# Kernel optimization log

Measured on AMD Instinct MI355X. Metric: run time of the kernel, lower is better.

## Reference

```python
"""One inference step (1 trunk layer) of a hybrid diffusion / flow-matching backbone.

Layer (shared by context and latent tokens, adaLN-modulated):
  x += 0.5 * gate1 * SwiGLU1(mod(rmsnorm(x)))                     (macaron half-step FFN)
  h  = mod(rmsnorm(x)); [p | q | k | v | gate logits] = h @ w_in  (single combined projection)
  A  = PoolMixer(p) @ w_br_pool   (4 channel groups, centred mean over 2/4/8/16 positions minus token)
  B  = Attn(q, k, v) @ w_br_att   (context: dense over context keys; latent: 2-D neighbourhood
                                   attention 8x16 + relative bias, plus all context keys in one softmax)
  x += gate2 * ((sig_A * A + sig_B * B) @ w_out)
  x += 0.5 * gate3 * SwiGLU2(mod(rmsnorm(x)))                     (macaron half-step FFN)

Inputs:
  x_prompt (BATCH, SEQ, D_MODEL)            context tokens of new requests
  x_sample (DEC_BATCH, DEC_SEQ, D_MODEL)    noisy latent tokens (grid, GRID_W columns)
  cache_k, cache_v (DEC_BATCH, DEPTH, PAST_LEN, N_HEADS, HEAD_DIM)  cached context keys / values
  c (DEC_BATCH, D_MODEL)                    conditioning vectors of the denoising requests
  c_ctx (D_MODEL,)                          learned constant conditioning for context tokens
  weights (leading DEPTH dim)
Returns the tuple (y_prompt, y_sample, new_k, new_v):
  y_prompt (BATCH, SEQ, D_MODEL)
  y_sample (DEC_BATCH, DEC_SEQ, D_MODEL)
  new_k, new_v (BATCH, DEPTH, SEQ, N_HEADS, HEAD_DIM)  context keys (QK-normed) / values
"""
import math
import jax, jax.numpy as jnp
from jax import lax

D_MODEL = 1024
BATCH = 32
SEQ = 256
DEPTH = 1
DEC_BATCH = 4
DEC_SEQ = 2048
PAST_LEN = 512

GRID_W = 64
N_HEADS = 8
HEAD_DIM = 64
D_ATT = N_HEADS * HEAD_DIM
N_POOL_GROUPS = 4
POOL_WINDOWS = (2, 4, 8, 16)
D_POOL = 512
POOL_GROUP_DIM = D_POOL // N_POOL_GROUPS
N_BRANCHES = 2
D_IN = D_POOL + 3 * D_ATT + N_BRANCHES * D_MODEL
D_FF = 2816
NA_KH = 8
NA_KW = 16
Q_BLOCK = 128
N_MOD = 9
EPS = 1e-6
NEG = -1e30


def rms_norm(x, g):
    xf = x.astype(jnp.float32)
    y = xf * lax.rsqrt(jnp.mean(xf * xf, axis=-1, keepdims=True) + EPS)
    return (y * g.astype(jnp.float32)).astype(x.dtype)


def adaln_params(cond, w_ada, b_ada):
    m = jax.nn.silu(cond) @ w_ada + b_ada
    m = m.reshape(-1, 1, N_MOD, D_MODEL)
    return [m[:, :, i] for i in range(N_MOD)]


def modulate(h, shift, scale):
    return h * (1.0 + scale) + shift


def swiglu(h, w_gu, w_dn):
    a, u = jnp.split(h @ w_gu, 2, axis=-1)
    return (jax.nn.silu(a) * u) @ w_dn


def pool_mixer(p, w_pool, pool_scale):
    B, L, _ = p.shape
    pg = p.reshape(B, L, N_POOL_GROUPS, POOL_GROUP_DIM)
    cs = jnp.cumsum(pg.astype(jnp.float32), axis=1)
    cs = jnp.concatenate([jnp.zeros_like(cs[:, :1]), cs], axis=1)
    t = jnp.arange(L)
    means = []
    for g, w in enumerate(POOL_WINDOWS):
        lo = jnp.clip(t - w // 2, 0, L)
        hi = jnp.clip(t + w // 2, 0, L)
        s = cs[:, hi, g] - cs[:, lo, g]
        means.append(s / (hi - lo).astype(jnp.float32)[None, :, None])
    mean = jnp.stack(means, axis=2)
    d = (mean - pg.astype(jnp.float32)).astype(p.dtype)
    y = jnp.einsum('blgc,gcd->blgd', d, w_pool)
    return y.reshape(B, L, D_POOL) * pool_scale


def context_attention(q, k, v):
    B, P, H, d = q.shape
    scale = 1.0 / math.sqrt(HEAD_DIM)
    qb = q.reshape(B, P // Q_BLOCK, Q_BLOCK, H, d).transpose(1, 0, 2, 3, 4)

    def one_block(q_blk):
        s = jnp.einsum('bqhd,bkhd->bhqk', q_blk, k).astype(jnp.float32) * scale
        pr = jax.nn.softmax(s, axis=-1).astype(v.dtype)
        return jnp.einsum('bhqk,bkhd->bqhd', pr, v)

    o = lax.map(one_block, qb)
    return o.transpose(1, 0, 2, 3, 4).reshape(B, P, H * d)


def latent_attention(q, k, v, k_ctx, v_ctx, rpb):
    B, L, H, d = q.shape
    rows = L // GRID_W
    kh = min(NA_KH, rows)
    scale = 1.0 / math.sqrt(HEAD_DIM)
    qg = q.reshape(B, rows, GRID_W, H, d)
    kg = k.reshape(B, rows, GRID_W, H, d)
    vg = v.reshape(B, rows, GRID_W, H, d)
    r = jnp.arange(rows)
    r0 = jnp.clip(r - kh // 2, 0, rows - kh)
    col = jnp.arange(GRID_W)
    c0 = jnp.clip(col - NA_KW // 2, 0, GRID_W - NA_KW)
    col_ok = (col[None, :] >= c0[:, None]) & (col[None, :] < c0[:, None] + NA_KW)
    dc_idx = jnp.clip(col[None, :] - col[:, None] + NA_KW - 1, 0, 2 * NA_KW - 2)
    col_bias = rpb.astype(jnp.float32)[:, :, dc_idx]
    col_bias = jnp.where(col_ok[None, None], col_bias, NEG)

    def one_row(args):
        q_row, r_q, r_start = args
        k_win = lax.dynamic_slice_in_dim(kg, r_start, kh, axis=1)
        v_win = lax.dynamic_slice_in_dim(vg, r_start, kh, axis=1)
        dr_idx = r_start + jnp.arange(kh) - r_q + NA_KH - 1
        bias = col_bias[:, dr_idx].transpose(0, 2, 1, 3)
        s_loc = jnp.einsum('bqhd,bikhd->bhqik', q_row, k_win).astype(jnp.float32) * scale
        s_loc = (s_loc + bias[None]).reshape(B, H, GRID_W, kh * GRID_W)
        s_ctx = jnp.einsum('bqhd,bphd->bhqp', q_row, k_ctx).astype(jnp.float32) * scale
        pr = jax.nn.softmax(jnp.concatenate([s_loc, s_ctx], axis=-1), axis=-1).astype(v.dtype)
        p_loc = pr[..., :kh * GRID_W].reshape(B, H, GRID_W, kh, GRID_W)
        p_ctx = pr[..., kh * GRID_W:]
        return (jnp.einsum('bhqik,bikhd->bqhd', p_loc, v_win)
                + jnp.einsum('bhqp,bphd->bqhd', p_ctx, v_ctx))

    o = lax.map(one_row, (qg.transpose(1, 0, 2, 3, 4), r, r0))
    return o.transpose(1, 0, 2, 3, 4).reshape(B, L, H * d)


def trunk_layer(x, mod, lp, k_ctx=None, v_ctx=None):
    sh1, sc1, g1, sh2, sc2, g2, sh3, sc3, g3 = mod
    B, L, _ = x.shape
    h = modulate(rms_norm(x, lp['g_ff1']), sh1, sc1)
    x = x + 0.5 * g1 * swiglu(h, lp['w_ff1_in'], lp['w_ff1_out'])

    h = modulate(rms_norm(x, lp['g_mix']), sh2, sc2)
    proj = h @ lp['w_in']
    o1 = D_POOL
    o2 = o1 + D_ATT
    o3 = o2 + D_ATT
    o4 = o3 + D_ATT
    p = proj[..., :o1]
    q = rms_norm(proj[..., o1:o2].reshape(B, L, N_HEADS, HEAD_DIM), lp['q_gain'])
    k = rms_norm(proj[..., o2:o3].reshape(B, L, N_HEADS, HEAD_DIM), lp['k_gain'])
    v = proj[..., o3:o4].reshape(B, L, N_HEADS, HEAD_DIM)
    gates = jax.nn.sigmoid(proj[..., o4:].astype(jnp.float32)).astype(x.dtype)
    gates = gates.reshape(B, L, N_BRANCHES, D_MODEL)

    a = pool_mixer(p, lp['w_pool'], lp['pool_scale']) @ lp['w_br_pool']
    if k_ctx is None:
        att = context_attention(q, k, v)
    else:
        att = latent_attention(q, k, v, k_ctx, v_ctx, lp['rpb'])
    b = att @ lp['w_br_att']
    merged = gates[:, :, 0] * a + gates[:, :, 1] * b
    x = x + g2 * (merged @ lp['w_out'])

    h = modulate(rms_norm(x, lp['g_ff2']), sh3, sc3)
    x = x + 0.5 * g3 * swiglu(h, lp['w_ff2_in'], lp['w_ff2_out'])
    return x, k, v


def setup_inputs(seed: int = 0) -> dict:
    key = jax.random.key(seed)
    ks = jax.random.split(key, 32)
    f32 = jnp.float32

    def nrm(k, shape, scale=1.0):
        return jax.random.normal(k, shape, f32) * scale

    def gain(k, shape):
        return 1.0 + 0.1 * jax.random.normal(k, shape, f32)

    D = D_MODEL
    return {
        "x_prompt": nrm(ks[0], (BATCH, SEQ, D)),
        "x_sample": nrm(ks[1], (DEC_BATCH, DEC_SEQ, D)),
        "cache_k": nrm(ks[2], (DEC_BATCH, DEPTH, PAST_LEN, N_HEADS, HEAD_DIM)),
        "cache_v": nrm(ks[3], (DEC_BATCH, DEPTH, PAST_LEN, N_HEADS, HEAD_DIM)),
        "c": nrm(ks[4], (DEC_BATCH, D)),
        "c_ctx": nrm(ks[5], (D,)),
        "w_ada": nrm(ks[6], (DEPTH, D, N_MOD * D), D ** -0.5),
        "b_ada": nrm(ks[7], (DEPTH, N_MOD * D), 0.02),
        "g_ff1": gain(ks[8], (DEPTH, D)),
        "w_ff1_in": nrm(ks[9], (DEPTH, D, 2 * D_FF), D ** -0.5),
        "w_ff1_out": nrm(ks[10], (DEPTH, D_FF, D), D_FF ** -0.5),
        "g_mix": gain(ks[11], (DEPTH, D)),
        "w_in": nrm(ks[12], (DEPTH, D, D_IN), D ** -0.5),
        "q_gain": gain(ks[13], (DEPTH, HEAD_DIM)),
        "k_gain": gain(ks[14], (DEPTH, HEAD_DIM)),
        "w_pool": nrm(ks[15], (DEPTH, N_POOL_GROUPS, POOL_GROUP_DIM, POOL_GROUP_DIM), POOL_GROUP_DIM ** -0.5),
        "pool_scale": gain(ks[16], (DEPTH, D_POOL)),
        "rpb": nrm(ks[17], (DEPTH, N_HEADS, 2 * NA_KH - 1, 2 * NA_KW - 1), 0.1),
        "w_br_pool": nrm(ks[18], (DEPTH, D_POOL, D), D_POOL ** -0.5),
        "w_br_att": nrm(ks[19], (DEPTH, D_ATT, D), D_ATT ** -0.5),
        "w_out": nrm(ks[20], (DEPTH, D, D), D ** -0.5),
        "g_ff2": gain(ks[21], (DEPTH, D)),
        "w_ff2_in": nrm(ks[22], (DEPTH, D, 2 * D_FF), D ** -0.5),
        "w_ff2_out": nrm(ks[23], (DEPTH, D_FF, D), D_FF ** -0.5),
    }


def reference(x_prompt, x_sample, cache_k, cache_v, c, c_ctx, w_ada, b_ada, g_ff1, w_ff1_in,
              w_ff1_out, g_mix, w_in, q_gain, k_gain, w_pool, pool_scale, rpb, w_br_pool,
              w_br_att, w_out, g_ff2, w_ff2_in, w_ff2_out):
    xp = x_prompt
    xs = x_sample
    new_ks = []
    new_vs = []
    for l in range(DEPTH):
        lp = {
            'g_ff1': g_ff1[l], 'w_ff1_in': w_ff1_in[l], 'w_ff1_out': w_ff1_out[l],
            'g_mix': g_mix[l], 'w_in': w_in[l], 'q_gain': q_gain[l], 'k_gain': k_gain[l],
            'w_pool': w_pool[l], 'pool_scale': pool_scale[l], 'rpb': rpb[l],
            'w_br_pool': w_br_pool[l], 'w_br_att': w_br_att[l], 'w_out': w_out[l],
            'g_ff2': g_ff2[l], 'w_ff2_in': w_ff2_in[l], 'w_ff2_out': w_ff2_out[l],
        }
        mod_ctx = adaln_params(c_ctx, w_ada[l], b_ada[l])
        xp, k_p, v_p = trunk_layer(xp, mod_ctx, lp)
        new_ks.append(k_p)
        new_vs.append(v_p)
        mod_lat = adaln_params(c, w_ada[l], b_ada[l])
        xs, _, _ = trunk_layer(xs, mod_lat, lp, cache_k[:, l], cache_v[:, l])
    new_k = jnp.stack(new_ks, axis=1)
    new_v = jnp.stack(new_vs, axis=1)
    return (xp, xs, new_k, new_v)
```

## Files before the change

kernel.hip:

```cpp
#include <hip/hip_runtime.h>
#include <hip/hip_cooperative_groups.h>
#include <cstdio>
#include <cstdint>
namespace cg = cooperative_groups;
namespace pg8 {
#define PG8_LAS __attribute__((address_space(3)))
typedef unsigned short bf16_t;
typedef short bf16x8 __attribute__((ext_vector_type(8)));
typedef float f32x4 __attribute__((ext_vector_type(4)));
typedef unsigned u32x4 __attribute__((ext_vector_type(4)));
constexpr int BM = 256, BK = 64, HALF = 128, HTB = HALF * BK * 2  , STAGE_BYTES = 8 * HTB, NXCD = 8, WGM = 8;

__host__ __device__ __forceinline__ int lds_byte(int r, int c) { const int st = (r >> 4) * 2 + (c >> 5), rr = r & 15, cc = c & 31, ob = rr * 64 + cc * 2; return st * 1024 + (ob ^ (((ob >> 9) & 1) << 5)); }
__host__ __device__ __forceinline__ void stage_rc(int b, int& R, int& C) { const int st = b / 1024, sb = b % 1024, swz = sb ^ (((sb >> 9) & 1) << 5); R = (st >> 1) * 16 + swz / 64; C = (st & 1) * 32 + (swz % 64) / 2; }
__host__ __device__ __forceinline__ int perm32(int rho) { const int n = rho >> 4, i = rho & 15; return 8 * (i >> 2) + 4 * n + (i & 3); }

struct Unit { int pm, pn, ord; };
struct Gemm { const bf16_t* A; const bf16_t* Bt; int M, N, K; };

struct StaticOrder {
    int nM, nN, nwg, G, c;
    __host__ __device__ void init(int M, int N, int G_, int c_) { nM = M / BM; nN = N / BM; nwg = nM * nN; G = G_; c = c_; }
    __host__ __device__ bool next(int i, Unit& u) const {
        const long L = (long)i * G + c; if (L >= nwg) return false;
        int wgid = (int)L; { const int q = nwg / NXCD, r = nwg % NXCD, xcd = wgid % NXCD, off = wgid / NXCD; wgid = (xcd < r ? xcd * (q + 1) : r * (q + 1) + (xcd - r) * q) + off; }
        const int nig = WGM * nN, gid = wgid / nig, fm = gid * WGM, gsz = (nM - fm) < WGM ? (nM - fm) : WGM;
        u.pm = fm + ((wgid % nig) % gsz); u.pn = (wgid % nig) / gsz; u.ord = i; return true;
    }
    __device__ __forceinline__ void a_ready(const Unit&) const {}
    __device__ __forceinline__ void done(const Unit&) const {}
};

__device__ __forceinline__ unsigned cvt_pk_bf16(float lo, float hi) { unsigned r; asm volatile("v_cvt_pk_bf16_f32 %0, %1, %2" : "=v"(r) : "v"(lo), "v"(hi)); return r; }
template <class Epi, class Sched, bool ALIGN_EPI = false, bool SP2 = false>
__device__ __forceinline__ void gemm_phase(PG8_LAS unsigned char* lds, const Gemm g, const Sched S, const Epi E) {
    const int tid = threadIdx.x, wid = __builtin_amdgcn_readfirstlane(tid >> 6), lane = tid & 63, wr = wid >> 2, wc = wid & 3, fr = lane & 15, fq = lane >> 4;
    const int K = g.K, nt = K / BK;
    unsigned voffA[2], voffB[2];
#pragma unroll
    for (int i = 0; i < 2; ++i) { int R, C; stage_rc(tid * 16 + i * 8192, R, C); const int Rb = Epi::PERM ? ((R & ~31) + perm32(R & 31)) : R;
        voffA[i] = (unsigned)(R * K + C) * 2u; voffB[i] = (unsigned)(Rb * K + C) * 2u; }
    const size_t kstep = (size_t)(BK * 2);
    const size_t hstep = (size_t)HALF * K * 2;
    const size_t tstep = 2 * hstep;
    const unsigned ldsw = (unsigned)wid * 1024u;
    const int aoff = lds_byte(wr * 64 + fr, fq * 8), boff = lds_byte(wc * 32 + fr, fq * 8);
#define PG8_SA(b, h) (((b) * 2 + (h)) * HTB)
#define PG8_SB(b, h) ((4 + (b) * 2 + (h)) * HTB)
#define PG8_STAGE(bufoff, gbase, voff) do { _Pragma("unroll") for (int _i = 0; _i < 2; ++_i) \
        __builtin_amdgcn_global_load_lds((const unsigned*)((const char*)(gbase) + (voff)[_i]), (PG8_LAS unsigned*)(lds + (bufoff) + ldsw + _i * 8192), 16, 0, 0); } while (0)
#define PG8_LDA(dst, b, h) do { _Pragma("unroll") for (int m = 0; m < 4; ++m) _Pragma("unroll") for (int k = 0; k < 2; ++k) dst[m][k] = *(const PG8_LAS bf16x8*)(lds + PG8_SA(b, h) + aoff + m * 2048 + k * 1024); } while (0)
#define PG8_LDB(dst, b, h) do { _Pragma("unroll") for (int n = 0; n < 2; ++n) _Pragma("unroll") for (int k = 0; k < 2; ++k) dst[n][k] = *(const PG8_LAS bf16x8*)(lds + PG8_SB(b, h) + boff + n * 2048 + k * 1024); } while (0)
#define PG8_MMA(ai, bj, At, Bt) do { __builtin_amdgcn_s_setprio(1); _Pragma("unroll") for (int m = 0; m < 4; ++m) _Pragma("unroll") for (int n = 0; n < 2; ++n) _Pragma("unroll") for (int k = 0; k < 2; ++k) \
        acc[ai][bj][m][n] = __builtin_amdgcn_mfma_f32_16x16x32_bf16(Bt[n][k], At[m][k], acc[ai][bj][m][n], 0, 0, 0); __builtin_amdgcn_s_setprio(0); } while (0)
#define PG8_WAIT_V(n) asm volatile("s_waitcnt vmcnt(" #n ")" ::: "memory")
#define PG8_WAIT_L(n) asm volatile("s_waitcnt lgkmcnt(" #n ")" ::: "memory")
#define PG8_BAR __builtin_amdgcn_s_barrier()
#define PG8_SCHED __builtin_amdgcn_sched_barrier(0)
    Unit cur, nxt; int ui = 0;
    if (!S.next(0, cur)) return;
    f32x4 acc[2][2][4][2];
#pragma unroll
    for (int a = 0; a < 2; ++a)
#pragma unroll
        for (int b = 0; b < 2; ++b)
#pragma unroll
            for (int m = 0; m < 4; ++m)
#pragma unroll
                for (int n = 0; n < 2; ++n) acc[a][b][m][n] = (f32x4){0.f, 0.f, 0.f, 0.f};
    bf16x8 At[4][2], B0[2][2], B1[2][2];
    const char* cA = (const char*)g.A + (size_t)cur.pm * tstep; const char* cB = (const char*)g.Bt + (size_t)cur.pn * tstep;
    S.a_ready(cur);
    if constexpr (SP2) {
        PG8_STAGE(PG8_SB(0, 0), cB, voffB); PG8_STAGE(PG8_SB(0, 1), cB + hstep, voffB); PG8_STAGE(PG8_SA(0, 0), cA, voffA); PG8_STAGE(PG8_SA(0, 1), cA + hstep, voffA);
        if (wr == 1) PG8_BAR;
        PG8_WAIT_V(2); PG8_BAR;
        PG8_STAGE(PG8_SB(1, 0), cB + kstep, voffB); PG8_STAGE(PG8_SA(1, 0), cA + kstep, voffA); PG8_STAGE(PG8_SB(1, 1), cB + hstep + kstep, voffB);
        PG8_WAIT_V(6); PG8_BAR;
    } else {
        PG8_STAGE(PG8_SB(0, 0), cB, voffB); PG8_STAGE(PG8_SA(0, 0), cA, voffA); PG8_STAGE(PG8_SB(0, 1), cB + hstep, voffB); PG8_STAGE(PG8_SA(0, 1), cA + hstep, voffA);
        if (wr == 1) PG8_BAR;
        PG8_WAIT_V(4); PG8_BAR;
        PG8_STAGE(PG8_SB(1, 0), cB + kstep, voffB); PG8_STAGE(PG8_SA(1, 0), cA + kstep, voffA); PG8_STAGE(PG8_SB(1, 1), cB + hstep + kstep, voffB);
        PG8_WAIT_V(6); PG8_BAR;
    }
    for (;;) {
        const bool has_next = S.next(ui + 1, nxt);
        const char* nA = has_next ? (const char*)g.A + (size_t)nxt.pm * tstep : cA; const char* nB = has_next ? (const char*)g.Bt + (size_t)nxt.pn * tstep : cB;
        for (int t = 0; t < nt; t += 2) {
            const bool last = (t == nt - 2);
            const char* a1 = cA + (size_t)(t + 1) * kstep;
            const char* a2 = last ? nA : cA + (size_t)(t + 2) * kstep; const char* b2 = last ? nB : cB + (size_t)(t + 2) * kstep;
            const char* a3 = a2 + kstep; const char* b3 = b2 + kstep;
            if (last && has_next) S.a_ready(nxt);
            if constexpr (SP2) {
            PG8_LDB(B0, 0, 0); PG8_LDB(B1, 0, 1); PG8_SCHED; PG8_LDA(At, 0, 0); PG8_STAGE(PG8_SA(1, 1), a1 + hstep, voffA);
            PG8_WAIT_V(8); PG8_WAIT_L(0); PG8_BAR; PG8_MMA(0, 0, At, B0); PG8_MMA(0, 1, At, B1); PG8_BAR; PG8_SCHED;
            PG8_LDA(At, 0, 1); PG8_STAGE(PG8_SB(0, 0), b2, voffB); PG8_STAGE(PG8_SB(0, 1), b2 + hstep, voffB); PG8_STAGE(PG8_SA(0, 0), a2, voffA);
            PG8_WAIT_V(8); PG8_WAIT_L(0); PG8_BAR; PG8_MMA(1, 0, At, B0); PG8_MMA(1, 1, At, B1); PG8_BAR; PG8_SCHED;
            PG8_LDB(B0, 1, 0); PG8_LDB(B1, 1, 1); PG8_SCHED; PG8_LDA(At, 1, 0); PG8_STAGE(PG8_SA(0, 1), a2 + hstep, voffA);
            PG8_WAIT_V(8); PG8_WAIT_L(0); PG8_BAR; PG8_MMA(0, 0, At, B0); PG8_MMA(0, 1, At, B1); PG8_BAR; PG8_SCHED;
            PG8_LDA(At, 1, 1); PG8_STAGE(PG8_SB(1, 0), b3, voffB); PG8_STAGE(PG8_SB(1, 1), b3 + hstep, voffB); PG8_STAGE(PG8_SA(1, 0), a3, voffA);
            PG8_WAIT_V(8); PG8_WAIT_L(0); PG8_BAR; PG8_MMA(1, 0, At, B0); PG8_MMA(1, 1, At, B1); PG8_BAR; PG8_SCHED;
            } else {
            PG8_LDB(B0, 0, 0); PG8_SCHED; PG8_LDA(At, 0, 0); PG8_STAGE(PG8_SA(1, 1), a1 + hstep, voffA);
            PG8_WAIT_L(8); PG8_BAR; PG8_WAIT_L(0); PG8_MMA(0, 0, At, B0); PG8_BAR; PG8_SCHED;
            PG8_LDB(B1, 0, 1); PG8_STAGE(PG8_SB(0, 0), b2, voffB);
            PG8_BAR; PG8_WAIT_L(0); PG8_MMA(0, 1, At, B1); PG8_BAR;
            PG8_LDA(At, 0, 1); PG8_STAGE(PG8_SA(0, 0), a2, voffA);
            PG8_BAR; PG8_WAIT_L(0); PG8_MMA(1, 0, At, B0); PG8_BAR; PG8_SCHED;
            PG8_STAGE(PG8_SB(0, 1), b2 + hstep, voffB);
            PG8_WAIT_V(6); PG8_BAR; PG8_MMA(1, 1, At, B1); PG8_BAR;
            PG8_LDB(B0, 1, 0); PG8_SCHED; PG8_LDA(At, 1, 0); PG8_STAGE(PG8_SA(0, 1), a2 + hstep, voffA);
            PG8_WAIT_L(8); PG8_BAR; PG8_WAIT_L(0); PG8_MMA(0, 0, At, B0); PG8_BAR; PG8_SCHED;
            PG8_LDB(B1, 1, 1); PG8_STAGE(PG8_SB(1, 0), b3, voffB);
            PG8_BAR; PG8_WAIT_L(0); PG8_MMA(0, 1, At, B1); PG8_BAR;
            PG8_LDA(At, 1, 1); PG8_STAGE(PG8_SA(1, 0), a3, voffA);
            PG8_BAR; PG8_WAIT_L(0); PG8_MMA(1, 0, At, B0); PG8_BAR; PG8_SCHED;
            PG8_STAGE(PG8_SB(1, 1), b3 + hstep, voffB);
            PG8_WAIT_V(6); PG8_BAR; PG8_MMA(1, 1, At, B1); PG8_BAR;
            }
        }
        if constexpr (ALIGN_EPI) { if (wr == 0) PG8_BAR; }
        if constexpr (!Epi::AFTER_DRAIN) { E(acc, cur, wr, wc, fr, fq); S.done(cur); }
        if (!has_next) break;
#pragma unroll
        for (int a = 0; a < 2; ++a)
#pragma unroll
            for (int b = 0; b < 2; ++b)
#pragma unroll
                for (int m = 0; m < 4; ++m)
#pragma unroll
                    for (int n = 0; n < 2; ++n) acc[a][b][m][n] = (f32x4){0.f, 0.f, 0.f, 0.f};
        cur = nxt; cA = nA; cB = nB; ++ui;
        if constexpr (ALIGN_EPI) { if (wr == 1) PG8_BAR; }
    }
    PG8_WAIT_V(0);
    if constexpr (!ALIGN_EPI) { if (wr == 0) PG8_BAR; }
    PG8_BAR;
    if constexpr (Epi::AFTER_DRAIN) { E.fused(acc, cur, wr, wc, fr, fq, lds, wid, lane); S.done(cur); }
#undef PG8_SA
#undef PG8_SB
#undef PG8_STAGE
#undef PG8_LDA
#undef PG8_LDB
#undef PG8_MMA
#undef PG8_WAIT_V
#undef PG8_WAIT_L
#undef PG8_BAR
#undef PG8_SCHED
}
}

#define LAS __attribute__((address_space(3)))
using pg8::bf16_t; using pg8::bf16x8; using pg8::f32x4; using pg8::u32x4;
typedef float f32x16 __attribute__((ext_vector_type(16)));
typedef float f32x2_t __attribute__((ext_vector_type(2)));
typedef __bf16 bf16x2_t __attribute__((ext_vector_type(2)));
typedef unsigned u32x2 __attribute__((ext_vector_type(2)));

constexpr int DM = 1024, NTOK = 16384, NCTX = 8192, DFF = 2816, DATT = 512, DIN = 4096, NMOD = 9;
constexpr float EPS = 1e-6f, LOG2E = 1.4426950408889634f;
constexpr size_t MiB = 1u << 20;
constexpr size_t WS_FF1IN = 0, WS_FF1OUT = 11 * MiB, WS_FF2IN = 17 * MiB, WS_FF2OUT = 28 * MiB, WS_WIN = 34 * MiB, WS_WBP = 42 * MiB, WS_WBA = 43 * MiB, WS_WOUT = 44 * MiB,
                 WS_WPOOL = 46 * MiB, WS_MOD = 47 * MiB, WS_KC = 48 * MiB, WS_VTC = 50 * MiB;
constexpr size_t WS_H = 52 * MiB;
constexpr size_t WS_ACT = 84 * MiB;
constexpr size_t WS_P = 172 * MiB;
constexpr size_t WS_Q = 204 * MiB;
constexpr size_t WS_K = 220 * MiB;
constexpr size_t WS_VT = 236 * MiB;
constexpr size_t WS_CTL = 252 * MiB, CTL_BYTES = 16384;
constexpr size_t WS_SS = 253 * MiB;
constexpr size_t WS_BVIN = 47 * MiB + 512 * 1024, WS_BVFF2 = WS_BVIN + 128 * 1024;
constexpr size_t WS_END = 254 * MiB;
static_assert(WS_END <= 256 * MiB, "d_ws map");
constexpr size_t KV_LAT = (size_t)32 * 8 * 8 * 2048;
constexpr size_t OUT_Y = 0, OUT_K = (size_t)NTOK * DM, OUT_V = OUT_K + (size_t)NCTX * DATT;

__device__ __forceinline__ unsigned pkbf(float lo, float hi) { f32x2_t v = {lo, hi}; bf16x2_t b = __builtin_convertvector(v, bf16x2_t); return __builtin_bit_cast(unsigned, b); }
__device__ __forceinline__ float bflo(unsigned w) { return __uint_as_float(w << 16); }
__device__ __forceinline__ float bfhi(unsigned w) { return __uint_as_float(w & 0xffff0000u); }
__device__ __forceinline__ float fast_sigmoid(float x) { return __builtin_amdgcn_rcpf(1.0f + __builtin_amdgcn_exp2f(-x * LOG2E)); }
__device__ __forceinline__ float wave_sum(float v) {
#pragma unroll
    for (int o = 1; o < 64; o <<= 1) v += __shfl_xor(v, o);
    return v;
}
__device__ __forceinline__ int cond_of_pm(int pm) { return pm < 32 ? 0 : 1 + ((pm - 32) >> 3); }

__device__ __forceinline__ float row_sumsq(const float* SS, int row, int fq) {
    const f32x4 a = *(const f32x4*)(SS + (size_t)row * 16 + 4 * fq); float s = (a[0] + a[1]) + (a[2] + a[3]);
    s += __shfl_xor(s, 16); s += __shfl_xor(s, 32); return s;
}
__device__ __forceinline__ float rstd_of(float sumsq) { return 1.0f / sqrtf(sumsq * (1.0f / DM) + EPS); }

__device__ __forceinline__ void rstd_table(const float* SS, const pg8::StaticOrder& S, LAS float* tbl, int nmax, int tid) {
    pg8::Unit u;
    for (int i = 0; i < nmax && S.next(i, u); ++i)
        if (tid < 256) { const f32x4* p = (const f32x4*)(SS + (size_t)(u.pm * 256 + tid) * 16); const f32x4 a = (p[0] + p[1]) + (p[2] + p[3]); tbl[i * 256 + tid] = rstd_of(((a[0] + a[1]) + (a[2] + a[3]))); }
    __syncthreads();
}

#define EPI_ROWS(ai, m) (u.pm * 256 + (ai) * 128 + wr * 64 + (m) * 16 + fr)

template <bool NORMED> struct EpiSwiGLU {
    static constexpr bool PERM = true, AFTER_DRAIN = false;
    unsigned char* ws; const LAS float* tbl; int nmax;
    __device__ __forceinline__ void operator()(const f32x4 (&acc)[2][2][4][2], const pg8::Unit& u, int wr, int wc, int fr, int fq) const {
        bf16_t* O = (bf16_t*)(ws + WS_ACT); const float* bvec = (const float*)(ws + WS_BVFF2); const float* SS = (const float*)(ws + WS_SS);
        const int col = u.pn * 128 + wc * 32 + 8 * fq;
        f32x4 bv[2][2];
        if (NORMED) { const float* bp = bvec + (size_t)cond_of_pm(u.pm) * (2 * DFF) + u.pn * 256 + wc * 32 + 8 * fq;
#pragma unroll
            for (int bj = 0; bj < 2; ++bj)
#pragma unroll
                for (int n = 0; n < 2; ++n) bv[bj][n] = *(const f32x4*)(bp + bj * 128 + 4 * n); }
#pragma unroll
        for (int ai = 0; ai < 2; ++ai)
#pragma unroll
            for (int m = 0; m < 4; ++m) {
                const int row = EPI_ROWS(ai, m);
                const float rs = NORMED ? (u.ord < nmax ? tbl[u.ord * 256 + ai * 128 + wr * 64 + m * 16 + fr] : rstd_of(row_sumsq(SS, row, fq))) : 1.f;
                float v[8];
#pragma unroll
                for (int n = 0; n < 2; ++n)
#pragma unroll
// ... 378 lines not shown
    float mx = s[R0];
#pragma unroll
    for (int r = R0 + 1; r < R1; ++r) mx = fmaxf(mx, s[r]);
    if (!LOCAL) mx *= C2;
    mx = fmaxf(mx, __shfl_xor(mx, 32));
    const float mnew = fmaxf(st.mrun, mx);
    if (__builtin_amdgcn_ballot_w64(mnew > st.mrun) != 0ull) {
        const float alpha = __builtin_amdgcn_exp2f(st.mrun - mnew);
        st.lrun *= alpha;
#pragma unroll
        for (int r = 0; r < 16; ++r) { st.o0[r] *= alpha; st.o1[r] *= alpha; }
        st.mrun = mnew;
    }
    float ps = 0.f;
#pragma unroll
    for (int r = 0; r < 16; ++r) { if (r >= R0 && r < R1) { s[r] = __builtin_amdgcn_exp2f(LOCAL ? s[r] - mnew : __builtin_fmaf(s[r], C2, -mnew)); ps += s[r]; } else s[r] = 0.f; }
    st.lrun += ps;
    u32x4 p0, p1;
    p0.x = pkbf(s[0], s[1]); p0.y = pkbf(s[2], s[3]); p0.z = pkbf(s[4], s[5]); p0.w = pkbf(s[6], s[7]);
    p1.x = pkbf(s[8], s[9]); p1.y = pkbf(s[10], s[11]); p1.z = pkbf(s[12], s[13]); p1.w = pkbf(s[14], s[15]);
    const bf16x8 pb0 = __builtin_bit_cast(bf16x8, p0), pb1 = __builtin_bit_cast(bf16x8, p1);
    if (FAR != 2) { st.o0 = MFMA32(f.v[0], pb0, st.o0); st.o1 = MFMA32(f.v[2], pb0, st.o1); }
    if (FAR != 1) { st.o0 = MFMA32(f.v[1], pb1, st.o0); st.o1 = MFMA32(f.v[3], pb1, st.o1); }
}
__device__ __forceinline__ void attn_wave(const bf16_t* Qp, bf16_t* Op, int nd, const bf16_t* KFd, const bf16_t* VFd,
                                          int nl, const bf16_t* KFl, const bf16_t* VFl, int rq, int r0, int g, const LAS float* rpbh, int lane) {
    const int r32 = lane & 31, hh = lane >> 5;
    bf16x8 qf[4];
#pragma unroll
    for (int d0 = 0; d0 < 4; ++d0) qf[d0] = *(const bf16x8*)(Qp + (size_t)r32 * DATT + d0 * 16 + 8 * hh);
    AttnState st;
#pragma unroll
    for (int r = 0; r < 16; ++r) { st.o0[r] = 0.f; st.o1[r] = 0.f; }
    st.mrun = -1e30f; st.lrun = 0.f;
    const int nt = nd + nl;
    const int qc = 32 * g + r32; int c0 = qc - 8; c0 = c0 < 0 ? 0 : (c0 > 48 ? 48 : c0);
    KVFrag f0, f1, f2;
#define ATT_LOAD(f, ti) do { const int ti_ = (ti); if (ti_ < nt) { if (ti_ < nd) kv_load(f, KFd + (size_t)ti_ * 2048, VFd + (size_t)ti_ * 2048, lane); \
        else { const int tx_ = 2 * r0 + (ti_ - nd); kv_load(f, KFl + (size_t)tx_ * 2048, VFl + (size_t)tx_ * 2048, lane); } } } while (0)
#define ATT_TILE(f, ti) do { const int ti_ = (ti); if (ti_ < nt) { if (ti_ < nd) attn_tile<false, 0>(st, f, qf, nullptr, 0); \
        else { const int tl_ = ti_ - nd, kb_ = 32 * (tl_ & 1) + 4 * hh; const LAS float* bq_ = rpbh + (r0 + (tl_ >> 1) - rq + 7) * 31 + (kb_ - qc + 15); \
            if ((tl_ & 1) == g) attn_tile<true, 0>(st, f, qf, bq_, kb_ - c0); else if (g == 0) attn_tile<true, 1>(st, f, qf, bq_, kb_ - c0); else attn_tile<true, 2>(st, f, qf, bq_, kb_ - c0); } } } while (0)
    ATT_LOAD(f0, 0); ATT_LOAD(f1, 1);
    for (int ti = 0; ti < nt; ti += 3) {
        ATT_LOAD(f2, ti + 2); ATT_TILE(f0, ti);
        ATT_LOAD(f0, ti + 3); ATT_TILE(f1, ti + 1);
        ATT_LOAD(f1, ti + 4); ATT_TILE(f2, ti + 2);
    }
#undef ATT_LOAD
#undef ATT_TILE
    float lrun = st.lrun; lrun += __shfl_xor(lrun, 32);
    const float inv = 1.0f / lrun;
    bf16_t* op = Op + (size_t)r32 * DATT + 4 * hh;
#pragma unroll
    for (int rg = 0; rg < 4; ++rg) {
        u32x2 w; w.x = pkbf(st.o0[4 * rg] * inv, st.o0[4 * rg + 1] * inv); w.y = pkbf(st.o0[4 * rg + 2] * inv, st.o0[4 * rg + 3] * inv); *(u32x2*)(op + 8 * rg) = w;
        u32x2 x; x.x = pkbf(st.o1[4 * rg] * inv, st.o1[4 * rg + 1] * inv); x.y = pkbf(st.o1[4 * rg + 2] * inv, st.o1[4 * rg + 3] * inv); *(u32x2*)(op + 32 + 8 * rg) = x;
    }
}

template <int HW> __device__ __forceinline__ void dpass_item(const float* ps, bf16_t* ds, int t0, int L) {
    f32x2_t x[32 + 2 * HW];
#pragma unroll
    for (int j = 0; j < 32 + 2 * HW; ++j) { const int t = t0 - HW + j; const bool ok = t >= 0 && t < L; const f32x2_t v = *(const f32x2_t*)(ps + (size_t)(ok ? t : t0) * DATT); x[j] = ok ? v : (f32x2_t){0.f, 0.f}; }
    f32x2_t s = {0.f, 0.f};
#pragma unroll
    for (int j = 0; j < 2 * HW; ++j) s += x[j];
#pragma unroll
    for (int i = 0; i < 32; ++i) {
        const int t = t0 + i; const int lo = t - HW < 0 ? 0 : t - HW, hi = t + HW > L ? L : t + HW;
        const f32x2_t d = s * (1.0f / (float)(hi - lo)) - x[i + HW];
        *(unsigned*)(ds + (size_t)t * DATT) = pkbf(d[0], d[1]);
        if (i < 31) s += x[i + 2 * HW] - x[i];
    }
}

__device__ __forceinline__ void mixer_phase(const Args& a, LAS unsigned char* lds, int tid, int lane, int wave, int G, int what, int vb) {
    unsigned char* ws = a.ws;
    if (what & 1) {
    const bf16_t* Q = (const bf16_t*)(ws + WS_Q); const bf16_t* Kb = (const bf16_t*)(ws + WS_K); const bf16_t* VT = (const bf16_t*)(ws + WS_VT);
    const bf16_t* KC = (const bf16_t*)(ws + WS_KC); const bf16_t* VTC = (const bf16_t*)(ws + WS_VTC);
    bf16_t* ATT = (bf16_t*)(ws + WS_H);
    LAS float* rpbl = (LAS float*)(lds + 1024);
    for (int i = tid; i < 8 * 15 * 31; i += 512) rpbl[i] = a.in[I_RPB][i] * LOG2E;
    __syncthreads();
    for (int u = vb; u < 256; u += G) {
        {
            const int ul = (u & 7) * 32 + (u >> 3), bh = ul >> 3, b = bh >> 3, h = bh & 7, rq = 4 * (ul & 7) + (wave >> 1), g = wave & 1;
            int r0 = rq - 4; r0 = r0 < 0 ? 0 : (r0 > 24 ? 24 : r0);
            const size_t row0 = (size_t)NCTX + (size_t)b * 2048 + rq * 64 + 32 * g;
            attn_wave(Q + row0 * DATT + h * 64, ATT + row0 * DATT + h * 64, 16, KC + (size_t)bh * 16 * 2048, VTC + (size_t)bh * 16 * 2048,
                      16, Kb + KV_LAT + (size_t)bh * 64 * 2048, VT + KV_LAT + (size_t)bh * 64 * 2048, rq, r0, g, rpbl + h * 15 * 31, lane);
        }
        {
            const int b = u >> 3, h = u & 7;
            const size_t row0 = (size_t)b * 256 + 32 * wave;
            attn_wave(Q + row0 * DATT + h * 64, ATT + row0 * DATT + h * 64, 8, Kb + (size_t)u * 8 * 2048, VT + (size_t)u * 8 * 2048,
                      0, Kb, VT, 0, 0, 0, rpbl, lane);
        }
    }
    }
    if (!(what & 2)) return;
    const float* P = (const float*)(ws + WS_P); bf16_t* D = (bf16_t*)(ws + WS_ACT + 64 * MiB);
    const int gw = blockIdx.x * 8 + wave, NGW = G * 8;
    for (int it = gw; it < (NTOK / 32) * 4; it += NGW) {
        const int g = it & 3, row0 = (it >> 2) * 32;
        int t0, L; if (row0 < NCTX) { t0 = row0 & 255; L = 256; } else { t0 = (row0 - NCTX) & 2047; L = 2048; }
        const float* ps = P + (size_t)(row0 - t0) * DATT + g * 128 + 2 * lane; bf16_t* ds = D + (size_t)(row0 - t0) * DATT + g * 128 + 2 * lane;
        if (g == 0) dpass_item<1>(ps, ds, t0, L); else if (g == 1) dpass_item<2>(ps, ds, t0, L); else if (g == 2) dpass_item<4>(ps, ds, t0, L); else dpass_item<8>(ps, ds, t0, L);
    }
}


typedef unsigned v4u __attribute__((ext_vector_type(4)));
#define XB_TMO      128
#define XB_XCNT(j)  (256  + 64 * (j))
#define XB_XSUB(j)  (1280 + 64 * (j))
#define XB_XGEN(j)  (2304 + 64 * (j))
#define XB_TOP      3328
#define XB_TOPGEN   3392
#define XCD_BAR_WORDS 3456
#define XB_SPIN_CAP (1u << 18)

__device__ __forceinline__ unsigned xb_ld(unsigned* p)              { return __hip_atomic_load(p, __ATOMIC_RELAXED, __HIP_MEMORY_SCOPE_AGENT); }
__device__ __forceinline__ unsigned xb_add(unsigned* p, unsigned v) { return __hip_atomic_fetch_add(p, v, __ATOMIC_RELAXED, __HIP_MEMORY_SCOPE_AGENT); }
__device__ __forceinline__ unsigned xb_xcc_id() { return (unsigned)__builtin_amdgcn_s_getreg((3 << 11) | 20) & 0xFu; }
#define XB_SPIN(cond, bar) do { unsigned _sp = 0; while (cond) { __builtin_amdgcn_s_sleep(1); \
    if ((++_sp & 255u) == 0u) { if (xb_ld(&(bar)[XB_TMO])) break; if (_sp > XB_SPIN_CAP) { atomicAdd(&(bar)[XB_TMO], 1u); break; } } } } while (0)

struct XcdBarrier {
    unsigned* bar; unsigned x;
    volatile LAS unsigned* st;
};

__device__ __forceinline__ XcdBarrier xcd_barrier_post(unsigned* bar, volatile LAS unsigned* st) {
    XcdBarrier b; b.bar = bar; b.x = xb_xcc_id(); b.st = st;
    if (threadIdx.x == 0) st[2] = xb_add(&bar[XB_XCNT(b.x)], 1u);
    return b;
}
__device__ __forceinline__ void xcd_barrier_complete(unsigned* bar, unsigned x, unsigned& nloc, unsigned& nx) {
    const unsigned G = gridDim.x * gridDim.y * gridDim.z;
    unsigned sum, cnt, mine, sp = 0u;
    for (;;) {
        sum = 0u; cnt = 0u; mine = 0u;
#pragma unroll
        for (unsigned j = 0; j < 16; ++j) { const unsigned c = xb_ld(&bar[XB_XCNT(j)]); sum += c; cnt += (c > 0u) ? 1u : 0u; mine = (j == x) ? c : mine; }
        if (sum == G) break;
        __builtin_amdgcn_s_sleep(1);
        if ((++sp & 255u) == 0u) { if (xb_ld(&bar[XB_TMO])) break; if (sp > XB_SPIN_CAP) { atomicAdd(&bar[XB_TMO], 1u); break; } }
    }
    nloc = mine > 0u ? mine : 1u; nx = cnt > 0u ? cnt : 1u;
}

__device__ __forceinline__ void xcd_barrier(const XcdBarrier& b) {
    asm volatile("s_waitcnt vmcnt(0)" ::: "memory");
    __syncthreads();
    if (threadIdx.x == 0) {
        unsigned* bar = b.bar;
        __builtin_amdgcn_s_waitcnt(0);
        unsigned nloc = b.st[0], nx = b.st[1];
        if (nloc == 0u) { xcd_barrier_complete(bar, b.x, nloc, nx); b.st[0] = nloc; b.st[1] = nx; }
        const unsigned old = xb_add(&bar[XB_XSUB(b.x)], 1u);
        const unsigned gen = old / nloc;
        if (old + 1u == (gen + 1u) * nloc) {
            __builtin_amdgcn_fence(__ATOMIC_RELEASE, "agent");
            asm volatile("s_waitcnt vmcnt(0)" ::: "memory");
            const unsigned og = xb_add(&bar[XB_TOP], 1u);
            const unsigned tg = og / nx;
            if (og + 1u == (tg + 1u) * nx) xb_add(&bar[XB_TOPGEN], 1u);
            else XB_SPIN(xb_ld(&bar[XB_TOPGEN]) == tg, bar);
            __builtin_amdgcn_fence(__ATOMIC_ACQUIRE, "agent");
            xb_add(&bar[XB_XGEN(b.x)], 1u);
            asm volatile("s_waitcnt vmcnt(0)" ::: "memory");
        } else {
            XB_SPIN(xb_ld(&bar[XB_XGEN(b.x)]) == gen, bar);
            __builtin_amdgcn_fence(__ATOMIC_ACQUIRE, "agent");
            asm volatile("s_waitcnt vmcnt(0)" ::: "memory");
        }
    }
    __syncthreads();
}

#ifndef PROBE_DUP
#define PROBE_DUP -1
#endif
constexpr int LDS_BYTES = 147456;
__global__ void __launch_bounds__(512, 2) mk_fwd(Args args) {
    extern __shared__ __attribute__((aligned(16))) unsigned char lds_raw[];
    LAS unsigned char* lds = (LAS unsigned char*)lds_raw;
    cg::grid_group grid = cg::this_grid();
    const int tid = threadIdx.x, lane = tid & 63, wave = __builtin_amdgcn_readfirstlane(tid >> 6), G = gridDim.x;
    unsigned char* ws = args.ws;
    const int lo = args.ph_lo, hi = args.ph_hi;
    if (tid < 64) ((LAS unsigned*)(lds + 131072))[tid] = 0u;
    __syncthreads();
    XcdBarrier bar = xcd_barrier_post((unsigned*)(ws + WS_CTL), (volatile LAS unsigned*)(lds + 131072 + 64));
    if (hi > 1000) grid.sync();
    const float* mod = (const float*)(ws + WS_MOD);
    float* Y = args.out + OUT_Y;
    bf16_t* H = (bf16_t*)(ws + WS_H); bf16_t* ACT = (bf16_t*)(ws + WS_ACT);
#define IN(k) (lo <= (k) && (k) < hi)
#define SEAM(k) do { if (IN(k) && IN((k) + 1)) xcd_barrier(bar); } while (0)
#define GEMM_PHASE(EPI, e, Aptr, Bptr, N_, K_) do { pg8::Gemm g_{(const bf16_t*)(Aptr), (const bf16_t*)(Bptr), NTOK, (N_), (K_)}; pg8::StaticOrder S_; S_.init(NTOK, (N_), G, vb); \
        pg8::gemm_phase<EPI, pg8::StaticOrder, true, true>(lds, g_, S_, e); } while (0)

    float* SSb = (float*)(ws + WS_SS); float* BVIN = (float*)(ws + WS_BVIN); float* BVFF2 = (float*)(ws + WS_BVFF2);
    const int gwv = blockIdx.x * 8 + wave, NGWv = G * 8;
#define PHASE(k, ...) if (IN(k)) { __VA_ARGS__ if (PROBE_DUP == (k)) { xcd_barrier(bar); __VA_ARGS__ } }
    PHASE(0, { phase0(args, lds, tid, lane, wave, G); }) SEAM(0);
    int vb = blockIdx.x;
    if (IN(0) && IN(1)) {
        volatile LAS unsigned* stw = (volatile LAS unsigned*)(lds + 131072 + 64);
        if (tid == 0) { const unsigned* bw = (const unsigned*)(ws + WS_CTL); bool ok = (G % 8 == 0) && bar.x < 8u;
            for (int j = 0; j < 8; ++j) ok = ok && (xb_ld((unsigned*)&bw[XB_XCNT(j)]) == (unsigned)(G / 8));
            stw[3] = ok ? (stw[2] * 8u + bar.x) : (unsigned)blockIdx.x; }
        __syncthreads();
        vb = (int)stw[3];
    }
    vb = __builtin_amdgcn_readfirstlane(vb);
    PHASE(1, { norm_phase(args.in[I_XP], args.in[I_XS], args.in[I_GFF1], mod, 0, H, G, wave, lane);
               bvec_items((const bf16_t*)(ws + WS_WIN), DIN, mod, 3, BVIN, gwv, NGWv, lane); }) SEAM(1);
    PHASE(2, { EpiSwiGLU<false> e{ws, nullptr, 0}; GEMM_PHASE(EpiSwiGLU<false>, e, H, ws + WS_FF1IN, 2 * DFF, DM);
               if (G == 256) { if (vb >= 128) late_copies(args, lds, lane, wave, (vb - 128) * 8 + wave, 1024); } else late_copies(args, lds, lane, wave, vb * 8 + wave, G * 8); }) SEAM(2);
    PHASE(3, { typedef EpiResid<true, 2, 1, 3> E3; E3 e{args.in[I_XP], (long)(args.in[I_XS] - args.in[I_XP]) - (long)NCTX * DM, Y, ws, args.in[I_GMIX]}; GEMM_PHASE(E3, e, ACT, ws + WS_FF1OUT, DM, DFF); }) SEAM(3);
    PHASE(4, { LAS float* tbl = (LAS float*)(lds + 141824); { pg8::StaticOrder S_; S_.init(NTOK, DIN, G, vb); rstd_table(SSb, S_, tbl, 5, tid); }
               EpiWin e{ws, args.out + OUT_K, args.in[I_QG], args.in[I_KG], lds + 131072 + 512, tbl, 5};
               GEMM_PHASE(EpiWin, e, H, ws + WS_WIN, DIN, DM); }) SEAM(4);
    PHASE(5, { mixer_phase(args, lds, tid, lane, wave, G, 3, vb); bvec_items((const bf16_t*)(ws + WS_FF2IN), 2 * DFF, mod, 6, BVFF2, gwv, NGWv, lane); }) SEAM(5);
    PHASE(6, { { EpiMix<1> e{ws, nullptr}; GEMM_PHASE(EpiMix<1>, e, ws + WS_ACT + 64 * MiB, ws + WS_WBP, DM, DATT); }
               { EpiMix<2> e{ws, nullptr}; GEMM_PHASE(EpiMix<2>, e, H, ws + WS_WBA, DM, DATT); } }) SEAM(6);
    if (IN(7)) { typedef EpiResid<true, 5, 2, 6> E8; E8 e{Y, 0L, Y, ws, args.in[I_GFF2]}; GEMM_PHASE(E8, e, ws + WS_P, ws + WS_WOUT, DM, DM); } SEAM(7);
    PHASE(8, { LAS float* tbl = (LAS float*)(lds + 131072 + 512); { pg8::StaticOrder S_; S_.init(NTOK, 2 * DFF, G, vb); rstd_table(SSb, S_, tbl, 15, tid); }
               EpiSwiGLU<true> e{ws, tbl, 15}; GEMM_PHASE(EpiSwiGLU<true>, e, H, ws + WS_FF2IN, 2 * DFF, DM); }) SEAM(8);
    if (IN(9)) { typedef EpiResid<false, 8, 1, 0> E10; E10 e{Y, 0L, Y, ws, nullptr}; GEMM_PHASE(E10, e, ACT, ws + WS_FF2OUT, DM, DFF); }
}

#ifndef MK_PER_PHASE
#define MK_PER_PHASE 0
#endif
extern "C" void kernel_launch(void* const* d_in, const int* in_sizes, int n_in, void* d_out, int out_size, void* d_ws, size_t ws_size, hipStream_t stream) {
    static int grid = 0;
    if (grid == 0) {
        if (n_in != 24 || ws_size < WS_END) { fprintf(stderr, "kernel_launch: unexpected n_in %d / ws_size %zu (need %zu)\n", n_in, ws_size, (size_t)WS_END); grid = -1; return; }
        int dev = 0, cus = 0, per_cu = 0;
        hipGetDevice(&dev); hipDeviceGetAttribute(&cus, hipDeviceAttributeMultiprocessorCount, dev);
        if (hipFuncSetAttribute((const void*)mk_fwd, hipFuncAttributeMaxDynamicSharedMemorySize, LDS_BYTES) != hipSuccess) { fprintf(stderr, "kernel_launch: hipFuncSetAttribute failed\n"); grid = -1; return; }
        if (hipOccupancyMaxActiveBlocksPerMultiprocessor(&per_cu, (const void*)mk_fwd, 512, LDS_BYTES) != hipSuccess || per_cu < 1) { fprintf(stderr, "kernel_launch: occupancy query says %d\n", per_cu); per_cu = 1; }
        (void)hipGetLastError();
        grid = cus * per_cu;
        fprintf(stderr, "kernel_launch: grid %d (cus %d x %d), ws %zu\n", grid, cus, per_cu, ws_size);
    }
    if (grid < 0) return;
    if (hipMemsetAsync((char*)d_ws + WS_CTL, 0, CTL_BYTES, stream) != hipSuccess) { fprintf(stderr, "kernel_launch: memset failed\n"); return; }
    Args a{};
    for (int i = 0; i < 24; ++i) a.in[i] = (const float*)d_in[i];
    a.out = (float*)d_out; a.ws = (unsigned char*)d_ws;
#if MK_PER_PHASE
    for (int p = 0; p < 10; ++p) { a.ph_lo = p; a.ph_hi = p + 1; hipLaunchKernelGGL(mk_fwd, dim3(grid), dim3(512), LDS_BYTES, stream, a); }
#else
    a.ph_lo = 0; a.ph_hi = 10;
    void* kargs[] = {&a};
    hipError_t e = hipLaunchCooperativeKernel((const void*)mk_fwd, dim3(grid), dim3(512), kargs, LDS_BYTES, stream);
    if (e != hipSuccess) fprintf(stderr, "kernel_launch: cooperative launch failed: %s (grid %d)\n", hipGetErrorString(e), grid);
#endif
}
```

Baseline: 908.9 us.

## Prefetch next GEMM's first weight tile into LDS during grid barriers

While waiting at the cross-XCD grid barrier between phases, waves 1-7 issue async global-to-LDS loads of the first B (weight) tile that the next GEMM phase will use. The following GEMM then skips staging that B tile for those waves. The aim is to hide weight-load latency behind barrier spin time. The risk is correctness: the prefetch assumes the LDS region is free at the barrier and that the schedule's first unit matches, and wave 0 still loads its own slice.

Measured after the change: 902.3 us. About the same (-0.7%).

```diff
diff --git a/kernel.hip b/kernel.hip
--- a/kernel.hip
+++ b/kernel.hip
@@ -20,8 +20,8 @@
 
 struct StaticOrder {
     int nM, nN, nwg, G, c;
-    __host__ __device__ void init(int M, int N, int G_, int c_) { nM = M / BM; nN = N / BM; nwg = nM * nN; G = G_; c = c_; }
-    __host__ __device__ bool next(int i, Unit& u) const {
+    __host__ __device__ __forceinline__ void init(int M, int N, int G_, int c_) { nM = M / BM; nN = N / BM; nwg = nM * nN; G = G_; c = c_; }
+    __host__ __device__ __forceinline__ bool next(int i, Unit& u) const {
         const long L = (long)i * G + c; if (L >= nwg) return false;
         int wgid = (int)L; { const int q = nwg / NXCD, r = nwg % NXCD, xcd = wgid % NXCD, off = wgid / NXCD; wgid = (xcd < r ? xcd * (q + 1) : r * (q + 1) + (xcd - r) * q) + off; }
         const int nig = WGM * nN, gid = wgid / nig, fm = gid * WGM, gsz = (nM - fm) < WGM ? (nM - fm) : WGM;
@@ -32,7 +32,7 @@
 };
 
 __device__ __forceinline__ unsigned cvt_pk_bf16(float lo, float hi) { unsigned r; asm volatile("v_cvt_pk_bf16_f32 %0, %1, %2" : "=v"(r) : "v"(lo), "v"(hi)); return r; }
-template <class Epi, class Sched, bool ALIGN_EPI = false, bool SP2 = false>
+template <class Epi, class Sched, bool ALIGN_EPI = false, bool SP2 = false, bool PRE = false>
 __device__ __forceinline__ void gemm_phase(PG8_LAS unsigned char* lds, const Gemm g, const Sched S, const Epi E) {
     const int tid = threadIdx.x, wid = __builtin_amdgcn_readfirstlane(tid >> 6), lane = tid & 63, wr = wid >> 2, wc = wid & 3, fr = lane & 15, fq = lane >> 4;
     const int K = g.K, nt = K / BK;
@@ -72,7 +72,8 @@
     const char* cA = (const char*)g.A + (size_t)cur.pm * tstep; const char* cB = (const char*)g.Bt + (size_t)cur.pn * tstep;
     S.a_ready(cur);
     if constexpr (SP2) {
-        PG8_STAGE(PG8_SB(0, 0), cB, voffB); PG8_STAGE(PG8_SB(0, 1), cB + hstep, voffB); PG8_STAGE(PG8_SA(0, 0), cA, voffA); PG8_STAGE(PG8_SA(0, 1), cA + hstep, voffA);
+        if (!(PRE && wid != 0)) { PG8_STAGE(PG8_SB(0, 0), cB, voffB); PG8_STAGE(PG8_SB(0, 1), cB + hstep, voffB); }
+        PG8_STAGE(PG8_SA(0, 0), cA, voffA); PG8_STAGE(PG8_SA(0, 1), cA + hstep, voffA);
         if (wr == 1) PG8_BAR;
         PG8_WAIT_V(2); PG8_BAR;
         PG8_STAGE(PG8_SB(1, 0), cB + kstep, voffB); PG8_STAGE(PG8_SA(1, 0), cA + kstep, voffA); PG8_STAGE(PG8_SB(1, 1), cB + hstep + kstep, voffB);
@@ -757,9 +758,22 @@
     nloc = mine > 0u ? mine : 1u; nx = cnt > 0u ? cnt : 1u;
 }
 
-__device__ __forceinline__ void xcd_barrier(const XcdBarrier& b) {
+__device__ __forceinline__ void xcd_barrier(const XcdBarrier& b, const char* pre_b = nullptr, int preK = 0, LAS unsigned char* lds = nullptr) {
     asm volatile("s_waitcnt vmcnt(0)" ::: "memory");
     __syncthreads();
+    if (pre_b != nullptr) {
+        const int tid_ = threadIdx.x, wid_ = __builtin_amdgcn_readfirstlane(tid_ >> 6);
+        if (wid_ != 0) {
+            unsigned voff_[2];
+#pragma unroll
+            for (int i = 0; i < 2; ++i) { int R, C; pg8::stage_rc(tid_ * 16 + i * 8192, R, C); const int Rb = (R & ~31) + pg8::perm32(R & 31); voff_[i] = (unsigned)(Rb * preK + C) * 2u; }
+#pragma unroll
+            for (int h = 0; h < 2; ++h)
+#pragma unroll
+                for (int i = 0; i < 2; ++i)
+                    __builtin_amdgcn_global_load_lds((const unsigned*)(pre_b + (size_t)h * pg8::HALF * preK * 2 + voff_[i]), (LAS unsigned*)(lds + (4 + h) * pg8::HTB + wid_ * 1024 + i * 8192), 16, 0, 0);
+        }
+    }
     if (threadIdx.x == 0) {
         unsigned* bar = b.bar;
         __builtin_amdgcn_s_waitcnt(0);
@@ -789,6 +803,9 @@
 #ifndef PROBE_DUP
 #define PROBE_DUP -1
 #endif
+#ifndef MK_PER_PHASE
+#define MK_PER_PHASE 0
+#endif
 constexpr int LDS_BYTES = 147456;
 __global__ void __launch_bounds__(512, 2) mk_fwd(Args args) {
     extern __shared__ __attribute__((aligned(16))) unsigned char lds_raw[];
@@ -806,9 +823,12 @@
     bf16_t* H = (bf16_t*)(ws + WS_H); bf16_t* ACT = (bf16_t*)(ws + WS_ACT);
 #define IN(k) (lo <= (k) && (k) < hi)
 #define SEAM(k) do { if (IN(k) && IN((k) + 1)) xcd_barrier(bar); } while (0)
-#define GEMM_PHASE(EPI, e, Aptr, Bptr, N_, K_) do { pg8::Gemm g_{(const bf16_t*)(Aptr), (const bf16_t*)(Bptr), NTOK, (N_), (K_)}; pg8::StaticOrder S_; S_.init(NTOK, (N_), G, vb); \
-        pg8::gemm_phase<EPI, pg8::StaticOrder, true, true>(lds, g_, S_, e); } while (0)
-
+#define SEAM_PRE(k, Bptr, N_, K_) do { if (IN(k) && IN((k) + 1)) { pg8::StaticOrder So_; So_.init(NTOK, (N_), G, vb); pg8::Unit uo_; const bool h_ = So_.next(0, uo_); \
+        xcd_barrier(bar, h_ ? (const char*)(Bptr) + (size_t)uo_.pn * 256 * (K_) * 2 : nullptr, (K_), lds); } } while (0)
+#define PRE_OF(k) (MK_PER_PHASE ? false : true)
+#define GEMM_PHASE(EPI, e, Aptr, Bptr, N_, K_) GEMM_PHASE_P(EPI, e, Aptr, Bptr, N_, K_, 0)
+#define GEMM_PHASE_P(EPI, e, Aptr, Bptr, N_, K_, PRE_) do { pg8::Gemm g_{(const bf16_t*)(Aptr), (const bf16_t*)(Bptr), NTOK, (N_), (K_)}; pg8::StaticOrder S_; S_.init(NTOK, (N_), G, vb); \
+        pg8::gemm_phase<EPI, pg8::StaticOrder, true, true, (PRE_)>(lds, g_, S_, e); } while (0)
     float* SSb = (float*)(ws + WS_SS); float* BVIN = (float*)(ws + WS_BVIN); float* BVFF2 = (float*)(ws + WS_BVFF2);
     const int gwv = blockIdx.x * 8 + wave, NGWv = G * 8;
 #define PHASE(k, ...) if (IN(k)) { __VA_ARGS__ if (PROBE_DUP == (k)) { xcd_barrier(bar); __VA_ARGS__ } }
@@ -824,25 +844,22 @@
     }
     vb = __builtin_amdgcn_readfirstlane(vb);
     PHASE(1, { norm_phase(args.in[I_XP], args.in[I_XS], args.in[I_GFF1], mod, 0, H, G, wave, lane);
-               bvec_items((const bf16_t*)(ws + WS_WIN), DIN, mod, 3, BVIN, gwv, NGWv, lane); }) SEAM(1);
-    PHASE(2, { EpiSwiGLU<false> e{ws, nullptr, 0}; GEMM_PHASE(EpiSwiGLU<false>, e, H, ws + WS_FF1IN, 2 * DFF, DM);
-               if (G == 256) { if (vb >= 128) late_copies(args, lds, lane, wave, (vb - 128) * 8 + wave, 1024); } else late_copies(args, lds, lane, wave, vb * 8 + wave, G * 8); }) SEAM(2);
-    PHASE(3, { typedef EpiResid<true, 2, 1, 3> E3; E3 e{args.in[I_XP], (long)(args.in[I_XS] - args.in[I_XP]) - (long)NCTX * DM, Y, ws, args.in[I_GMIX]}; GEMM_PHASE(E3, e, ACT, ws + WS_FF1OUT, DM, DFF); }) SEAM(3);
+               bvec_items((const bf16_t*)(ws + WS_WIN), DIN, mod, 3, BVIN, gwv, NGWv, lane); }) SEAM_PRE(1, ws + WS_FF1IN, 2 * DFF, DM);
+    PHASE(2, { EpiSwiGLU<false> e{ws, nullptr, 0}; GEMM_PHASE_P(EpiSwiGLU<false>, e, H, ws + WS_FF1IN, 2 * DFF, DM, PRE_OF(2));
+               if (G == 256) { if (vb >= 128) late_copies(args, lds, lane, wave, (vb - 128) * 8 + wave, 1024); } else late_copies(args, lds, lane, wave, vb * 8 + wave, G * 8); }) SEAM_PRE(2, ws + WS_FF1OUT, DM, DFF);
+    PHASE(3, { typedef EpiResid<true, 2, 1, 3> E3; E3 e{args.in[I_XP], (long)(args.in[I_XS] - args.in[I_XP]) - (long)NCTX * DM, Y, ws, args.in[I_GMIX]}; GEMM_PHASE_P(E3, e, ACT, ws + WS_FF1OUT, DM, DFF, PRE_OF(3)); }) SEAM_PRE(3, ws + WS_WIN, DIN, DM);
     PHASE(4, { LAS float* tbl = (LAS float*)(lds + 141824); { pg8::StaticOrder S_; S_.init(NTOK, DIN, G, vb); rstd_table(SSb, S_, tbl, 5, tid); }
                EpiWin e{ws, args.out + OUT_K, args.in[I_QG], args.in[I_KG], lds + 131072 + 512, tbl, 5};
-               GEMM_PHASE(EpiWin, e, H, ws + WS_WIN, DIN, DM); }) SEAM(4);
-    PHASE(5, { mixer_phase(args, lds, tid, lane, wave, G, 3, vb); bvec_items((const bf16_t*)(ws + WS_FF2IN), 2 * DFF, mod, 6, BVFF2, gwv, NGWv, lane); }) SEAM(5);
-    PHASE(6, { { EpiMix<1> e{ws, nullptr}; GEMM_PHASE(EpiMix<1>, e, ws + WS_ACT + 64 * MiB, ws + WS_WBP, DM, DATT); }
-               { EpiMix<2> e{ws, nullptr}; GEMM_PHASE(EpiMix<2>, e, H, ws + WS_WBA, DM, DATT); } }) SEAM(6);
-    if (IN(7)) { typedef EpiResid<true, 5, 2, 6> E8; E8 e{Y, 0L, Y, ws, args.in[I_GFF2]}; GEMM_PHASE(E8, e, ws + WS_P, ws + WS_WOUT, DM, DM); } SEAM(7);
+               GEMM_PHASE_P(EpiWin, e, H, ws + WS_WIN, DIN, DM, PRE_OF(4)); }) SEAM(4);
+    PHASE(5, { mixer_phase(args, lds, tid, lane, wave, G, 3, vb); bvec_items((const bf16_t*)(ws + WS_FF2IN), 2 * DFF, mod, 6, BVFF2, gwv, NGWv, lane); }) SEAM_PRE(5, ws + WS_WBP, DM, DATT);
+    PHASE(6, { { EpiMix<1> e{ws, nullptr}; GEMM_PHASE_P(EpiMix<1>, e, ws + WS_ACT + 64 * MiB, ws + WS_WBP, DM, DATT, PRE_OF(6)); }
+               { EpiMix<2> e{ws, nullptr}; GEMM_PHASE(EpiMix<2>, e, H, ws + WS_WBA, DM, DATT); } }) SEAM_PRE(6, ws + WS_WOUT, DM, DM);
+    if (IN(7)) { typedef EpiResid<true, 5, 2, 6> E8; E8 e{Y, 0L, Y, ws, args.in[I_GFF2]}; GEMM_PHASE_P(E8, e, ws + WS_P, ws + WS_WOUT, DM, DM, PRE_OF(7)); } SEAM_PRE(7, ws + WS_FF2IN, 2 * DFF, DM);
     PHASE(8, { LAS float* tbl = (LAS float*)(lds + 131072 + 512); { pg8::StaticOrder S_; S_.init(NTOK, 2 * DFF, G, vb); rstd_table(SSb, S_, tbl, 15, tid); }
-               EpiSwiGLU<true> e{ws, tbl, 15}; GEMM_PHASE(EpiSwiGLU<true>, e, H, ws + WS_FF2IN, 2 * DFF, DM); }) SEAM(8);
-    if (IN(9)) { typedef EpiResid<false, 8, 1, 0> E10; E10 e{Y, 0L, Y, ws, nullptr}; GEMM_PHASE(E10, e, ACT, ws + WS_FF2OUT, DM, DFF); }
-}
-
-#ifndef MK_PER_PHASE
-#define MK_PER_PHASE 0
-#endif
+               EpiSwiGLU<true> e{ws, tbl, 15}; GEMM_PHASE_P(EpiSwiGLU<true>, e, H, ws + WS_FF2IN, 2 * DFF, DM, PRE_OF(8)); }) SEAM_PRE(8, ws + WS_FF2OUT, DM, DFF);
+    if (IN(9)) { typedef EpiResid<false, 8, 1, 0> E10; E10 e{Y, 0L, Y, ws, nullptr}; GEMM_PHASE_P(E10, e, ACT, ws + WS_FF2OUT, DM, DFF, PRE_OF(9)); }
+}
+
 extern "C" void kernel_launch(void* const* d_in, const int* in_sizes, int n_in, void* d_out, int out_size, void* d_ws, size_t ws_size, hipStream_t stream) {
     static int grid = 0;
     if (grid == 0) {
```
